# Optimization experiments

Hardware: AMD Instinct MI355X
Metric: run time of the kernel (lower is better)

The kernel has to match this reference:

```python
"""Hybrid bidirectional encoder layer (Griffin-style gated parallel branches).

Per layer (adaLN conditioning from c on every sub-layer):
  1. macaron half-step SwiGLU FFN (pre-RMSNorm, residual weight 1/2)
  2. token mixing: one combined input projection, columns partitioned into
       [Fourier channel groups | MLA q-latent | MLA kv-latent | MLA rotary key | 2 branch gates]
     branch A: real part of 2-D DFT over (positions, group channels) per channel group, linear map to D_MODEL
     branch B: multi-head latent attention (low-rank q and kv, decoupled shared rotary key), bidirectional,
               swept over 128-query blocks, projected to D_MODEL
     merge: per-channel sigmoid gates (one per branch) from the normalised input, sum, one output projection
  3. macaron half-step SwiGLU FFN
Final RMSNorm.

Inputs: x (BATCH, SEQ, D_MODEL) f32, c (BATCH, D_MODEL) f32, positions (BATCH, SEQ) int32,
per-layer weights stacked on a leading DEPTH axis. Output: (BATCH, SEQ, D_MODEL).
"""
import jax, jax.numpy as jnp
from jax import lax

D_MODEL = 1024
BATCH = 4
SEQ = 8192
DEPTH = 1

FOURIER_GROUPS = 4
FOURIER_WIDTH = D_MODEL // 2
FOURIER_GROUP_DIM = FOURIER_WIDTH // FOURIER_GROUPS
MLA_HEADS = 8
QK_NOPE_DIM = 64
QK_ROPE_DIM = 32
V_HEAD_DIM = (D_MODEL // 2) // MLA_HEADS
Q_LORA_RANK = 384
KV_LORA_RANK = 256
Q_BLOCK = 128
ROPE_THETA = 10000.0
D_FF = 2816
NORM_EPS = 1e-6
N_ADA = 9
W_IN_COLS = FOURIER_WIDTH + Q_LORA_RANK + KV_LORA_RANK + QK_ROPE_DIM + 2 * D_MODEL
SPLIT_1 = FOURIER_WIDTH
SPLIT_2 = SPLIT_1 + Q_LORA_RANK
SPLIT_3 = SPLIT_2 + KV_LORA_RANK
SPLIT_4 = SPLIT_3 + QK_ROPE_DIM


def rms_norm(x, g):
    x32 = x.astype(jnp.float32)
    y = x32 * lax.rsqrt(jnp.mean(x32 * x32, axis=-1, keepdims=True) + NORM_EPS)
    return (y * g.astype(jnp.float32)).astype(x.dtype)


def modulate(h, shift, scale):
    return h * (1 + scale[:, None, :]) + shift[:, None, :]


def swiglu(h, w_gate, w_up, w_down):
    return (jax.nn.silu(h @ w_gate) * (h @ w_up)) @ w_down


def rope_tables(positions):
    half = QK_ROPE_DIM // 2
    inv_freq = 1.0 / (ROPE_THETA ** (jnp.arange(half, dtype=jnp.float32) * 2.0 / QK_ROPE_DIM))
    ang = positions.astype(jnp.float32)[..., None] * inv_freq
    return jnp.cos(ang), jnp.sin(ang)


def apply_rope(x, cos, sin):
    x32 = x.astype(jnp.float32)
    x1, x2 = jnp.split(x32, 2, axis=-1)
    out = jnp.concatenate([x1 * cos - x2 * sin, x2 * cos + x1 * sin], axis=-1)
    return out.astype(x.dtype)


def fourier_mix(u):
    b, s, _ = u.shape
    ug = u.reshape(b, s, FOURIER_GROUPS, FOURIER_GROUP_DIM).astype(jnp.float32)
    f = jnp.fft.fft2(ug, axes=(1, 3), norm="ortho").real
    return f.reshape(b, s, FOURIER_WIDTH).astype(u.dtype)


def mla_attention(q_lat, kv_lat, k_rope, positions, q_norm, w_q_up, kv_norm, w_kv_up):
    b, s, _ = q_lat.shape
    q = (rms_norm(q_lat, q_norm) @ w_q_up).reshape(b, s, MLA_HEADS, QK_NOPE_DIM + QK_ROPE_DIM)
    kv = (rms_norm(kv_lat, kv_norm) @ w_kv_up).reshape(b, s, MLA_HEADS, QK_NOPE_DIM + V_HEAD_DIM)
    q_nope, q_rot = q[..., :QK_NOPE_DIM], q[..., QK_NOPE_DIM:]
    k_nope, v = kv[..., :QK_NOPE_DIM], kv[..., QK_NOPE_DIM:]
    cos, sin = rope_tables(positions)
    q_rot = apply_rope(q_rot, cos[:, :, None, :], sin[:, :, None, :])
    k_rot = apply_rope(k_rope, cos, sin)
    sm_scale = (QK_NOPE_DIM + QK_ROPE_DIM) ** -0.5
    q_nope = q_nope * sm_scale
    q_rot = q_rot * sm_scale
    n_blk = s // Q_BLOCK
    qn_b = q_nope.reshape(b, n_blk, Q_BLOCK, MLA_HEADS, QK_NOPE_DIM).transpose(1, 0, 2, 3, 4)
    qr_b = q_rot.reshape(b, n_blk, Q_BLOCK, MLA_HEADS, QK_ROPE_DIM).transpose(1, 0, 2, 3, 4)

    def attend(blk):
        qn_i, qr_i = blk
        scores = (jnp.einsum('bqhd,bkhd->bhqk', qn_i, k_nope)
                  + jnp.einsum('bqhr,bkr->bhqk', qr_i, k_rot))
        p = jax.nn.softmax(scores.astype(jnp.float32), axis=-1).astype(v.dtype)
        return jnp.einsum('bhqk,bkhd->bqhd', p, v)

    o = lax.map(attend, (qn_b, qr_b))
    return o.transpose(1, 0, 2, 3, 4).reshape(b, s, MLA_HEADS * V_HEAD_DIM)


def setup_inputs(seed: int = 0) -> dict:
    key = jax.random.key(seed)
    ks = jax.random.split(key, 24)
    f32 = jnp.float32

    def w(k, shape, fan_in, gain=1.0):
        return (jax.random.normal(k, shape, f32) * (gain * fan_in ** -0.5)).astype(f32)

    def gain(k, shape):
        return 1.0 + 0.02 * jax.random.normal(k, shape, f32)

    L, D = DEPTH, D_MODEL
    x = jax.random.normal(ks[0], (BATCH, SEQ, D), f32)
    c = jax.random.normal(ks[1], (BATCH, D), f32)
    offs = jax.random.randint(ks[2], (BATCH, 1), 0, 1024, dtype=jnp.int32)
    positions = (offs + jnp.arange(SEQ, dtype=jnp.int32)[None, :]).astype(jnp.int32)
    return {
        "x": x,
        "c": c,
        "positions": positions,
        "ada_w": w(ks[3], (L, D, N_ADA * D), D, 0.2),
        "ada_b": 0.02 * jax.random.normal(ks[4], (L, N_ADA * D), f32),
        "ffn1_norm": gain(ks[5], (L, D)),
        "ffn1_w_gate": w(ks[6], (L, D, D_FF), D),
        "ffn1_w_up": w(ks[7], (L, D, D_FF), D),
        "ffn1_w_down": w(ks[8], (L, D_FF, D), D_FF),
        "mix_norm": gain(ks[9], (L, D)),
        "w_in": w(ks[10], (L, D, W_IN_COLS), D),
        "q_norm": gain(ks[11], (L, Q_LORA_RANK)),
        "w_q_up": w(ks[12], (L, Q_LORA_RANK, MLA_HEADS * (QK_NOPE_DIM + QK_ROPE_DIM)), Q_LORA_RANK),
        "kv_norm": gain(ks[13], (L, KV_LORA_RANK)),
        "w_kv_up": w(ks[14], (L, KV_LORA_RANK, MLA_HEADS * (QK_NOPE_DIM + V_HEAD_DIM)), KV_LORA_RANK),
        "w_fourier_out": w(ks[15], (L, FOURIER_WIDTH, D), FOURIER_WIDTH),
        "w_mla_out": w(ks[16], (L, MLA_HEADS * V_HEAD_DIM, D), MLA_HEADS * V_HEAD_DIM),
        "w_out": w(ks[17], (L, D, D), D),
        "ffn2_norm": gain(ks[18], (L, D)),
        "ffn2_w_gate": w(ks[19], (L, D, D_FF), D),
        "ffn2_w_up": w(ks[20], (L, D, D_FF), D),
        "ffn2_w_down": w(ks[21], (L, D_FF, D), D_FF),
        "final_norm": gain(ks[22], (D,)),
    }


def reference(x, c, positions, ada_w, ada_b, ffn1_norm, ffn1_w_gate, ffn1_w_up, ffn1_w_down,
              mix_norm, w_in, q_norm, w_q_up, kv_norm, w_kv_up, w_fourier_out, w_mla_out, w_out,
              ffn2_norm, ffn2_w_gate, ffn2_w_up, ffn2_w_down, final_norm):
    c_act = jax.nn.silu(c)
    for l in range(DEPTH):
        mod = c_act @ ada_w[l] + ada_b[l]
        (sh1, sc1, g1, sh2, sc2, g2, sh3, sc3, g3) = jnp.split(mod, N_ADA, axis=-1)

        h = modulate(rms_norm(x, ffn1_norm[l]), sh1, sc1)
        x = x + 0.5 * g1[:, None, :] * swiglu(h, ffn1_w_gate[l], ffn1_w_up[l], ffn1_w_down[l])

        h = modulate(rms_norm(x, mix_norm[l]), sh2, sc2)
        z = h @ w_in[l]
        u_f, q_lat, kv_lat, k_rope, gate_logits = jnp.split(
            z, [SPLIT_1, SPLIT_2, SPLIT_3, SPLIT_4], axis=-1)
        y_a = fourier_mix(u_f) @ w_fourier_out[l]
        y_b = mla_attention(q_lat, kv_lat, k_rope, positions, q_norm[l], w_q_up[l],
                            kv_norm[l], w_kv_up[l]) @ w_mla_out[l]
        gate_a, gate_b = jnp.split(jax.nn.sigmoid(gate_logits), 2, axis=-1)
        y = (gate_a * y_a + gate_b * y_b) @ w_out[l]
        x = x + g2[:, None, :] * y

        h = modulate(rms_norm(x, ffn2_norm[l]), sh3, sc3)
        x = x + 0.5 * g3[:, None, :] * swiglu(h, ffn2_w_gate[l], ffn2_w_up[l], ffn2_w_down[l])
    return rms_norm(x, final_norm)
```

## Files before the change

kernel.hip:

```cpp
#include <hip/hip_runtime.h>
#include <cstdio>
#include <cstdint>

#define LAS __attribute__((address_space(3)))
#define GAS __attribute__((address_space(1)))
typedef unsigned short bf16_t;
typedef short bf16x8 __attribute__((ext_vector_type(8)));
typedef short s16x4 __attribute__((ext_vector_type(4)));
typedef float f32x4 __attribute__((ext_vector_type(4)));
typedef float f32x2 __attribute__((ext_vector_type(2)));
typedef float f32x16 __attribute__((ext_vector_type(16)));
typedef unsigned u32x4 __attribute__((ext_vector_type(4)));
typedef unsigned u32x2 __attribute__((ext_vector_type(2)));

#ifndef MK_SINGLE
#define MK_SINGLE 1
#endif

constexpr int BATCH = 4, SEQ = 8192, DM = 1024, MTOK = BATCH * SEQ, DFF = 2816, NADA = 9 * DM;
constexpr int NWIN = 3840;
constexpr int QLR = 384, KVLR = 256, NQ = 768, NKV = 1024, ZLW = 768;
constexpr float NORM_EPS = 1e-6f;
constexpr float SCQ = 0.10206207261596575f * 1.4426950408889634f;

// ... 150 lines not shown
    if constexpr (ALIGN_EPI) { if (wr == 1) PG8_BAR; }
  }
  PG8_WAIT_V(0);
  if constexpr (!ALIGN_EPI) { if (wr == 0) PG8_BAR; }
  PG8_BAR;
#undef PG8_SA
#undef PG8_SB
#undef PG8_STAGE
#undef PG8_LDA
#undef PG8_LDB
#undef PG8_MMA
#undef PG8_WAIT_V
#undef PG8_WAIT_L
#undef PG8_BAR
#undef PG8_SCHED
}

typedef f32x4 Acc[2][2][4][2];
struct EpiSwiglu { static constexpr bool PERM = true; bf16_t* O;
  __device__ __forceinline__ void operator()(const Acc& acc, const Unit& u, int wr, int wc, int fr, int fq) const {
    const int row0 = u.pm * BM + wr * 64 + fr, col0 = u.pn * 128 + wc * 32 + 8 * fq;
#pragma unroll
    for (int ai = 0; ai < 2; ++ai)
#pragma unroll
      for (int m = 0; m < 4; ++m) { bf16_t* p = O + (size_t)(row0 + ai * HALF + m * 16) * DFF + col0; f32x4 r[2];
#pragma unroll
        for (int n = 0; n < 2; ++n)
#pragma unroll
          for (int j = 0; j < 4; ++j) { const float gv = acc[ai][0][m][n][j], uv = acc[ai][1][m][n][j]; r[n][j] = gv * fast_sigmoid(gv) * uv; }
        *(u32x4*)p = pack8(r[0], r[1]); }
  }
};
struct EpiResid { static constexpr bool PERM = false; const float* base; float* out; const float* gvec; float coef;
  __device__ __forceinline__ void operator()(const Acc& acc, const Unit& u, int wr, int wc, int fr, int fq) const {
    const int row0 = u.pm * BM + wr * 64 + fr, col0 = u.pn * BM + wc * 32 + 4 * fq; const float* g = gvec + (size_t)(u.pm >> 5) * NADA;
    f32x4 gv[2][2];
#pragma unroll
    for (int bj = 0; bj < 2; ++bj)
#pragma unroll
      for (int n = 0; n < 2; ++n) gv[bj][n] = *(const f32x4*)(g + col0 + bj * HALF + n * 16) * coef;
#pragma unroll
    for (int ai = 0; ai < 2; ++ai)
#pragma unroll
      for (int m = 0; m < 4; ++m) { const size_t off = (size_t)(row0 + ai * HALF + m * 16) * DM + col0;
#pragma unroll
        for (int bj = 0; bj < 2; ++bj)
#pragma unroll
          for (int n = 0; n < 2; ++n) { const f32x4 b = *(const f32x4*)(base + off + bj * HALF + n * 16); *(f32x4*)(out + off + bj * HALF + n * 16) = b + gv[bj][n] * acc[ai][bj][m][n]; } }
  }
};
struct EpiWin { static constexpr bool PERM = true; bf16_t *V, *GATES, *ZL, *KR; float *rsq_q, *rsq_kv; const float* rope;
  __device__ __forceinline__ void operator()(const Acc& acc, const Unit& u, int wr, int wc, int fr, int fq) const {
    const int row0 = u.pm * BM + wr * 64 + fr, cw = wc * 32 + 8 * fq;
    if (u.pn < 4) {
#pragma unroll
      for (int ai = 0; ai < 2; ++ai)
#pragma unroll
        for (int m = 0; m < 4; ++m)
#pragma unroll
          for (int bj = 0; bj < 2; ++bj) *(u32x4*)(V + (size_t)(row0 + ai * HALF + m * 16) * 1024 + u.pn * 256 + bj * HALF + cw) = pack8(acc[ai][bj][m][0], acc[ai][bj][m][1]);
    } else if (u.pn < 12) {
#pragma unroll
      for (int ai = 0; ai < 2; ++ai)
#pragma unroll
        for (int m = 0; m < 4; ++m)
#pragma unroll
          for (int bj = 0; bj < 2; ++bj) { f32x4 a = acc[ai][bj][m][0], b = acc[ai][bj][m][1];
#pragma unroll
            for (int j = 0; j < 4; ++j) { a[j] = fast_sigmoid(a[j]); b[j] = fast_sigmoid(b[j]); }
            *(u32x4*)(GATES + (size_t)(row0 + ai * HALF + m * 16) * 2048 + (u.pn - 4) * 256 + bj * HALF + cw) = pack8(a, b); }
    } else {
#pragma unroll
      for (int bj = 0; bj < 2; ++bj) { const int zc0 = (u.pn - 12) * 256 + bj * HALF;
        if (zc0 < 640) { float* rsq = zc0 < 384 ? rsq_q : rsq_kv;
#pragma unroll
          for (int ai = 0; ai < 2; ++ai)
#pragma unroll
            for (int m = 0; m < 4; ++m) { const int row = row0 + ai * HALF + m * 16; const f32x4 a = acc[ai][bj][m][0], b = acc[ai][bj][m][1];
              *(u32x4*)(ZL + (size_t)row * ZLW + zc0 + cw) = pack8(a, b);
              float ss = (a[0] * a[0] + a[1] * a[1]) + (a[2] * a[2] + a[3] * a[3]) + (b[0] * b[0] + b[1] * b[1]) + (b[2] * b[2] + b[3] * b[3]);
              ss += __shfl_xor(ss, 16); ss += __shfl_xor(ss, 32);
              if (fq == 0) __hip_atomic_fetch_add(rsq + row, ss, __ATOMIC_RELAXED, __HIP_MEMORY_SCOPE_AGENT); }
        } else if (wc == 0) {
#pragma unroll
          for (int ai = 0; ai < 2; ++ai)
#pragma unroll
            for (int m = 0; m < 4; ++m) { const int row = row0 + ai * HALF + m * 16; const f32x4 a = acc[ai][bj][m][0], b = acc[ai][bj][m][1];
              const f32x4 cs = *(const f32x4*)(rope + (size_t)row * 32 + 4 * fq), sn = *(const f32x4*)(rope + (size_t)row * 32 + 16 + 4 * fq);
              f32x4 oa, ob;
              oa[0] = a[0] * cs[0] - a[1] * sn[0]; oa[1] = a[1] * cs[0] + a[0] * sn[0]; oa[2] = a[2] * cs[1] - a[3] * sn[1]; oa[3] = a[3] * cs[1] + a[2] * sn[1];
              ob[0] = b[0] * cs[2] - b[1] * sn[2]; ob[1] = b[1] * cs[2] + b[0] * sn[2]; ob[2] = b[2] * cs[3] - b[3] * sn[3]; ob[3] = b[3] * cs[3] + b[2] * sn[3];
              *(u32x4*)(KR + (size_t)row * 32 + 8 * fq) = pack8(oa, ob); }
        }
      }
    }
  }
};
struct EpiQ { static constexpr bool PERM = true; bf16_t* Q; const float* rsq; const float* rope;
  __device__ __forceinline__ void operator()(const Acc& acc, const Unit& u, int wr, int wc, int fr, int fq) const {
    const int row0 = u.pm * BM + wr * 64 + fr;
#pragma unroll
    for (int ai = 0; ai < 2; ++ai)
#pragma unroll
      for (int m = 0; m < 4; ++m) { const unsigned row = (unsigned)(row0 + ai * HALF + m * 16); const float rs = rsqrtf(rsq[row] * (1.0f / QLR) + NORM_EPS);
#pragma unroll
        for (int bj = 0; bj < 2; ++bj) { const unsigned c0 = (unsigned)(u.pn * BM + bj * HALF + wc * 32 + 8 * fq), d = c0 % 96u;
          f32x4 a = acc[ai][bj][m][0] * rs, b = acc[ai][bj][m][1] * rs;
          if (d >= 64u) { const unsigned j0 = (d - 64u) >> 1; const f32x4 cs = *(const f32x4*)(rope + (row * 32u + j0)), sn = *(const f32x4*)(rope + (row * 32u + 16u + j0));
            f32x4 oa, ob;
            oa[0] = a[0] * cs[0] - a[1] * sn[0]; oa[1] = a[1] * cs[0] + a[0] * sn[0]; oa[2] = a[2] * cs[1] - a[3] * sn[1]; oa[3] = a[3] * cs[1] + a[2] * sn[1];
            ob[0] = b[0] * cs[2] - b[1] * sn[2]; ob[1] = b[1] * cs[2] + b[0] * sn[2]; ob[2] = b[2] * cs[3] - b[3] * sn[3]; ob[3] = b[3] * cs[3] + b[2] * sn[3];
            a = oa; b = ob; }
          *(u32x4*)(Q + (row * (unsigned)NQ + c0)) = pack8(a, b);
          asm volatile("" ::: "memory"); } }
  }
};
struct EpiKV { static constexpr bool PERM = true; bf16_t* KV; const float* rsq;
  __device__ __forceinline__ void operator()(const Acc& acc, const Unit& u, int wr, int wc, int fr, int fq) const {
    const int row0 = u.pm * BM + wr * 64 + fr;
#pragma unroll
    for (int ai = 0; ai < 2; ++ai)
#pragma unroll
      for (int m = 0; m < 4; ++m) { const int row = row0 + ai * HALF + m * 16; const float rs = rsqrtf(rsq[row] * (1.0f / KVLR) + NORM_EPS);
#pragma unroll
        for (int bj = 0; bj < 2; ++bj) { const int c0 = u.pn * BM + bj * HALF + wc * 32 + 8 * fq;
          *(u32x4*)(KV + (size_t)row * NKV + c0) = pack8(acc[ai][bj][m][0] * rs, acc[ai][bj][m][1] * rs); } }
  }
};
template <bool ADD, int GOFF> struct EpiMerge { static constexpr bool PERM = true; bf16_t* YM; const bf16_t* G;
  __device__ __forceinline__ void operator()(const Acc& acc, const Unit& u, int wr, int wc, int fr, int fq) const {
    const int row0 = u.pm * BM + wr * 64 + fr;
#pragma unroll
    for (int ai = 0; ai < 2; ++ai)
#pragma unroll
      for (int m = 0; m < 4; ++m) { const int row = row0 + ai * HALF + m * 16;
#pragma unroll
        for (int bj = 0; bj < 2; ++bj) { const int c0 = u.pn * BM + bj * HALF + wc * 32 + 8 * fq;
          const u32x4 gw = *(const u32x4*)(G + (size_t)row * 2048 + GOFF + c0);
          f32x4 a = acc[ai][bj][m][0], b = acc[ai][bj][m][1];
#ifndef DBG_NOGATE
          a[0] *= bf_lo(gw.x); a[1] *= bf_hi(gw.x); a[2] *= bf_lo(gw.y); a[3] *= bf_hi(gw.y); b[0] *= bf_lo(gw.z); b[1] *= bf_hi(gw.z); b[2] *= bf_lo(gw.w); b[3] *= bf_hi(gw.w);
#else
          a[0] += 1e-30f * bf_lo(gw.x);
#endif
          bf16_t* p = YM + (size_t)row * DM + c0;
          if (ADD) { const u32x4 t = *(const u32x4*)p;
            a[0] += bf_lo(t.x); a[1] += bf_hi(t.x); a[2] += bf_lo(t.y); a[3] += bf_hi(t.y); b[0] += bf_lo(t.z); b[1] += bf_hi(t.z); b[2] += bf_lo(t.w); b[3] += bf_hi(t.w); }
          *(u32x4*)p = pack8(a, b); } }
  }
};
}

namespace attn {
constexpr int SHM_V = 64 * 64 * 2, SHM_K = 64 * 256, LDS_BYTES = 2 * SHM_V + 2 * SHM_K + 8 * 64 * 4;
constexpr float THRL = 11.5f;
#define KSWZ(row, colB) ((row) * 256 + ((colB) ^ (((row) & 7) << 4)))
__device__ __forceinline__ int crow(int r, int hi) { return (r & 3) + 8 * (r >> 2) + 4 * hi; }
typedef short v4i16_t __attribute__((ext_vector_type(4)));
__device__ __forceinline__ s16x4 vtr(const LAS unsigned char* p) { return __builtin_bit_cast(s16x4, __builtin_amdgcn_ds_read_tr16_b64_v4i16((LAS v4i16_t*)p)); }
__device__ __forceinline__ int swap23(int k) { return (k & ~0xC) | ((k & 4) << 1) | ((k & 8) >> 1); }
__device__ __forceinline__ int v_rd_base(int lane) { return ((lane & 3) << 3) | (((lane >> 2) & 3) << 6) | (((lane >> 4) & 1) << 5) | (((lane >> 5) & 1) << 8); }
template <int NB> __device__ __forceinline__ int t_st(int k, int n) { const int kk = swap23(k); return ((kk >> 3) * NB + (n >> 5)) * 512 + ((kk & 7) * 32 + (n & 31)) * 2; }
template <int NB> __device__ __forceinline__ bf16x8 t_frag(const LAS unsigned char* base, int ks, int nb) {
  const s16x4 l = vtr(base + nb * 512 + ks * (1024 * NB)), h = vtr(base + nb * 512 + ks * (1024 * NB) + 512 * NB);
  return (bf16x8){l[0], l[1], l[2], l[3], h[0], h[1], h[2], h[3]};
}
template <int NB> __device__ __forceinline__ int t_stn(int k, int n) { return ((k >> 3) * NB + (n >> 5)) * 512 + ((k & 7) * 32 + (n & 31)) * 2; }
template <bool FIRST> __device__ __forceinline__ float partialSM(f32x16& p0, f32x16& p1, float& mhat, f32x16& negm) {
  float a = fmaxf(fmaxf(p0[0], p0[1]), p0[2]), b = fmaxf(fmaxf(p1[0], p1[1]), p1[2]);
#pragma unroll
  for (int r = 3; r < 15; r += 2) { a = fmaxf(fmaxf(a, p0[r]), p0[r + 1]); b = fmaxf(fmaxf(b, p1[r]), p1[r + 1]); }
  float pmax = fmaxf(fmaxf(a, b), fmaxf(p0[15], p1[15]));
  { auto rr = __builtin_amdgcn_permlane32_swap(__float_as_uint(pmax), __float_as_uint(pmax), false, false);
    pmax = fmaxf(__uint_as_float(rr[0]), __uint_as_float(rr[1])); }
  float alpha = 1.f;
  if (FIRST || !__builtin_expect(__all(pmax <= THRL), 1)) {
    const float dl = FIRST ? pmax : fmaxf(pmax, 0.f);
    mhat += dl;
#pragma unroll
    for (int r = 0; r < 16; ++r) { p0[r] -= dl; p1[r] -= dl; negm[r] = -mhat; }
    if (!FIRST) alpha = __builtin_amdgcn_exp2f(-dl);
  }
#pragma unroll
  for (int r = 0; r < 16; ++r) p0[r] = __builtin_amdgcn_exp2f(p0[r]);
  return alpha;
}
__device__ __forceinline__ void finishSM(f32x16& p0, f32x16& p1, bf16x8& pa0, bf16x8& pa1, bf16x8& pa2, bf16x8& pa3) {
#pragma unroll
  for (int r = 0; r < 16; ++r) p1[r] = __builtin_amdgcn_exp2f(p1[r]);
#define PK8(P, BASE, OUT) do { u32x4 w = {cvt_pk_bf16(P[BASE + 0], P[BASE + 1]), cvt_pk_bf16(P[BASE + 2], P[BASE + 3]), cvt_pk_bf16(P[BASE + 4], P[BASE + 5]), cvt_pk_bf16(P[BASE + 6], P[BASE + 7])}; \
    OUT = __builtin_bit_cast(bf16x8, w); } while (0)
  PK8(p0, 0, pa0); PK8(p0, 8, pa1); PK8(p1, 0, pa2); PK8(p1, 8, pa3);
#undef PK8
}
__device__ __forceinline__ void qkt(f32x16& p0, f32x16& p1, const LAS unsigned char* Ks, const bf16x8* qr, const f32x16& negm, int r32, int hi) {
#pragma unroll
  for (int d0 = 0; d0 < 6; ++d0) { const int cb = (d0 * 16 + hi * 8) * 2;
    const bf16x8 b0 = *(const LAS bf16x8*)(Ks + KSWZ(r32, cb));
    const bf16x8 b1 = *(const LAS bf16x8*)(Ks + KSWZ(32 + r32, cb));
    if (d0 == 0) { p0 = __builtin_amdgcn_mfma_f32_32x32x16_bf16(b0, qr[0], negm, 0, 0, 0); p1 = __builtin_amdgcn_mfma_f32_32x32x16_bf16(b1, qr[0], negm, 0, 0, 0); }
    else { p0 = __builtin_amdgcn_mfma_f32_32x32x16_bf16(b0, qr[d0], p0, 0, 0, 0); p1 = __builtin_amdgcn_mfma_f32_32x32x16_bf16(b1, qr[d0], p1, 0, 0, 0); } }
}
__device__ __forceinline__ void pv2(f32x16* o, f32x16& ol, const LAS unsigned char* vb, bf16x8 pa0, bf16x8 pa1, bf16x8 pa2, bf16x8 pa3) {
  const bf16x8 ones = {0x3F80, 0x3F80, 0x3F80, 0x3F80, 0x3F80, 0x3F80, 0x3F80, 0x3F80};
#pragma unroll
  for (int d0 = 0; d0 < 2; ++d0) {
    const bf16x8 v0 = t_frag<2>(vb, 0, d0), v1 = t_frag<2>(vb, 1, d0), v2 = t_frag<2>(vb, 2, d0), v3 = t_frag<2>(vb, 3, d0);
    o[d0] = __builtin_amdgcn_mfma_f32_32x32x16_bf16(pa0, v0, o[d0], 0, 0, 0);
    o[d0] = __builtin_amdgcn_mfma_f32_32x32x16_bf16(pa1, v1, o[d0], 0, 0, 0);
    o[d0] = __builtin_amdgcn_mfma_f32_32x32x16_bf16(pa2, v2, o[d0], 0, 0, 0);
    o[d0] = __builtin_amdgcn_mfma_f32_32x32x16_bf16(pa3, v3, o[d0], 0, 0, 0);
  }
  ol = __builtin_amdgcn_mfma_f32_32x32x16_bf16(pa0, ones, ol, 0, 0, 0);
  ol = __builtin_amdgcn_mfma_f32_32x32x16_bf16(pa1, ones, ol, 0, 0, 0);
  ol = __builtin_amdgcn_mfma_f32_32x32x16_bf16(pa2, ones, ol, 0, 0, 0);
  ol = __builtin_amdgcn_mfma_f32_32x32x16_bf16(pa3, ones, ol, 0, 0, 0);
}
__device__ __forceinline__ unsigned f2bf(float f) { unsigned u = __float_as_uint(f); return (u + 0x7fffu + ((u >> 16) & 1u)) >> 16; }

__device__ __forceinline__ void attn_unit(int b, int h, int qb, const bf16_t* Q, const bf16_t* KV, const bf16_t* KR, bf16_t* O, LAS unsigned char* lds, const int wid) {
  const int lane = fresh_lane(), tid = wid * 64 + lane, r32 = lane & 31, hi = lane >> 5;
  LAS unsigned char* V_lds = lds; LAS unsigned char* K_lds = lds + 2 * SHM_V;
  LAS float* ws = (LAS float*)(lds + 2 * SHM_V + 2 * SHM_K) + wid * 64; LAS float* li_l = ws; LAS float* al_l = ws + 32;
  float mhat = 0.f; f32x16 o[2] = {}; f32x16 ol = {}; f32x16 negm = {}; bf16x8 qr[6];
  const size_t tok0 = (size_t)b * SEQ;
  const bf16_t* Qw = Q + (tok0 + qb * 256 + wid * 32 + r32) * NQ + h * 96 + hi * 8;
#pragma unroll
  for (int d0 = 0; d0 < 6; ++d0) qr[d0] = *(const bf16x8*)(Qw + d0 * 16);
  const int srow = tid >> 3, sch = tid & 7;
  const bf16_t* kp = KV + (tok0 + srow) * NKV + h * 128 + sch * 8; const bf16_t* vp = kp + 64; const bf16_t* rp = KR + (tok0 + srow) * 32 + sch * 4;
  const int kst = KSWZ(srow, sch * 16), vst = t_stn<2>(srow, sch * 8), rst = KSWZ(srow, 128 + (sch >> 1) * 16) + (sch & 1) * 8;
  const LAS unsigned char* vb0 = V_lds + v_rd_base(lane);
  bf16x8 ksA, vsA, ksB, vsB; u32x2 rsA, rsB;
#define SLOAD(S, k0) do { ks##S = *(const bf16x8*)(kp + (size_t)(k0) * NKV); vs##S = *(const bf16x8*)(vp + (size_t)(k0) * NKV); rs##S = *(const u32x2*)(rp + (size_t)(k0) * 32); } while (0)
#define SWRITE(bf, S) do { *(LAS bf16x8*)(K_lds + (bf) * SHM_K + kst) = ks##S; *(LAS bf16x8*)(V_lds + (bf) * SHM_V + vst) = vs##S; *(LAS u32x2*)(K_lds + (bf) * SHM_K + rst) = rs##S; } while (0)
#define SWAIT() asm volatile("s_waitcnt vmcnt(3)" ::: "memory")
#define RESC(a) do { if (__any((a) != 1.f)) { if (hi == 0) al_l[r32] = (a); LDS_WAIT(); \
    _Pragma("unroll") for (int r = 0; r < 16; ++r) { const float f_ = al_l[crow(r, hi)]; o[0][r] *= f_; o[1][r] *= f_; ol[r] *= f_; } } } while (0)
#define SBAR() __builtin_amdgcn_sched_barrier(0)
  f32x16 pA0, pA1, pB0, pB1; float alpha; constexpr int NT = SEQ / 64;
  int ka[4];
#pragma unroll
  for (int j = 0; j < 4; ++j) ka[j] = KSWZ(r32, j * 32 + hi * 16);
  const bf16x8 ones = {0x3F80, 0x3F80, 0x3F80, 0x3F80, 0x3F80, 0x3F80, 0x3F80, 0x3F80};
  bf16x8 kfA0, kfA1, kfB0, kfB1, kfC0, kfC1, vf0, vf1, vf2, vf3, wf0, wf1, wf2, wf3; u32x4 pw0, pw1, pw2, pw3;
#define KRD(S, d0, KB) do { kf##S##0 = *(const LAS bf16x8*)((KB) + ka[(d0) & 3] + ((d0) >> 2) * 128); kf##S##1 = *(const LAS bf16x8*)((KB) + ka[(d0) & 3] + ((d0) >> 2) * 128 + 8192); } while (0)
#define MF(A, B, C) __builtin_amdgcn_mfma_f32_32x32x16_bf16(A, B, C, 0, 0, 0)
#define PKW(P, B) (u32x4){cvt_pk_bf16(P[B], P[B + 1]), cvt_pk_bf16(P[B + 2], P[B + 3]), cvt_pk_bf16(P[B + 4], P[B + 5]), cvt_pk_bf16(P[B + 6], P[B + 7])}
#define PAF(k) __builtin_bit_cast(bf16x8, pw##k)
#define PIN(x) asm volatile("" : "+v"(x))
#define EX3(X, B) do { X[B] = __builtin_amdgcn_exp2f(X[B]); X[B + 1] = __builtin_amdgcn_exp2f(X[B + 1]); X[B + 2] = __builtin_amdgcn_exp2f(X[B + 2]); PIN(X); } while (0)
#define EX2(X, B) do { X[B] = __builtin_amdgcn_exp2f(X[B]); X[B + 1] = __builtin_amdgcn_exp2f(X[B + 1]); PIN(X); } while (0)
#define PHASE_A(C0, C1, P0, P1, KB, VB, PREV) do { \
    KRD(A, 0, KB); KRD(B, 1, KB); SBAR(); \
    C0 = MF(kfA0, qr[0], negm); if (PREV) vf0 = t_frag<2>(VB, 0, 0); SBAR(); \
    C1 = MF(kfA1, qr[0], negm); KRD(C, 2, KB); SBAR(); \
    C0 = MF(kfB0, qr[1], C0); if (PREV) vf1 = t_frag<2>(VB, 1, 0); SBAR(); \
    C1 = MF(kfB1, qr[1], C1); KRD(A, 3, KB); SBAR(); \
    C0 = MF(kfC0, qr[2], C0); if (PREV) { vf2 = t_frag<2>(VB, 2, 0); pw0 = PKW(P0, 0); PIN(pw0); } SBAR(); \
    C1 = MF(kfC1, qr[2], C1); KRD(B, 4, KB); SBAR(); \
    C0 = MF(kfA0, qr[3], C0); if (PREV) { vf3 = t_frag<2>(VB, 3, 0); pw1 = PKW(P0, 8); PIN(pw1); } SBAR(); \
    C1 = MF(kfA1, qr[3], C1); KRD(C, 5, KB); SBAR(); \
    C0 = MF(kfB0, qr[4], C0); if (PREV) { pw2 = PKW(P1, 0); PIN(pw2); } SBAR(); \
    C1 = MF(kfB1, qr[4], C1); SBAR(); \
    C0 = MF(kfC0, qr[5], C0); if (PREV) { pw3 = PKW(P1, 8); PIN(pw3); } SBAR(); \
    C1 = MF(kfC1, qr[5], C1); SBAR(); } while (0)
#define DECIDE(C0, C1, FIRST) do { \
    float a_ = fmaxf(fmaxf(C0[0], C0[1]), C0[2]), b_ = fmaxf(fmaxf(C1[0], C1[1]), C1[2]); \
    _Pragma("unroll") for (int r = 3; r < 15; r += 2) { a_ = fmaxf(fmaxf(a_, C0[r]), C0[r + 1]); b_ = fmaxf(fmaxf(b_, C1[r]), C1[r + 1]); } \
    float pmax = fmaxf(fmaxf(a_, b_), fmaxf(C0[15], C1[15])); \
    { auto rr = __builtin_amdgcn_permlane32_swap(__float_as_uint(pmax), __float_as_uint(pmax), false, false); pmax = fmaxf(__uint_as_float(rr[0]), __uint_as_float(rr[1])); } \
    alpha = 1.f; \
    if ((FIRST) || !__builtin_expect(__all(pmax <= THRL), 1)) { const float dl = (FIRST) ? pmax : fmaxf(pmax, 0.f); mhat += dl; \
      _Pragma("unroll") for (int r = 0; r < 16; ++r) { C0[r] -= dl; C1[r] -= dl; negm[r] = -mhat; } \
      if (!(FIRST)) alpha = __builtin_amdgcn_exp2f(-dl); } SBAR(); } while (0)
#define PHASE_B(C0, C1, VB) do { \
    o[0] = MF(PAF(0), vf0, o[0]); EX3(C0, 0); wf0 = t_frag<2>(VB, 0, 1); SBAR(); \
    o[0] = MF(PAF(1), vf1, o[0]); EX3(C0, 3); wf1 = t_frag<2>(VB, 1, 1); SBAR(); \
    o[0] = MF(PAF(2), vf2, o[0]); EX3(C0, 6); wf2 = t_frag<2>(VB, 2, 1); SBAR(); \
    o[0] = MF(PAF(3), vf3, o[0]); EX3(C0, 9); wf3 = t_frag<2>(VB, 3, 1); SBAR(); \
    ol = MF(PAF(0), ones, ol); EX3(C0, 12); SBAR(); \
    ol = MF(PAF(1), ones, ol); C0[15] = __builtin_amdgcn_exp2f(C0[15]); PIN(C0); EX2(C1, 0); SBAR(); \
    ol = MF(PAF(2), ones, ol); EX3(C1, 2); SBAR(); \
    ol = MF(PAF(3), ones, ol); EX3(C1, 5); SBAR(); \
    o[1] = MF(PAF(0), wf0, o[1]); EX2(C1, 8); SBAR(); \
    o[1] = MF(PAF(1), wf1, o[1]); EX2(C1, 10); SBAR(); \
    o[1] = MF(PAF(2), wf2, o[1]); EX2(C1, 12); SBAR(); \
    o[1] = MF(PAF(3), wf3, o[1]); EX2(C1, 14); SBAR(); } while (0)
#define EXALL(C0, C1) do { _Pragma("unroll") for (int r = 0; r < 16; ++r) { C0[r] = __builtin_amdgcn_exp2f(C0[r]); C1[r] = __builtin_amdgcn_exp2f(C1[r]); } } while (0)
  const LAS unsigned char* Kb0 = K_lds; const LAS unsigned char* Kb1 = K_lds + SHM_K; const LAS unsigned char* Vb0 = vb0; const LAS unsigned char* Vb1 = vb0 + SHM_V;
  SLOAD(A, 0); VM_WAIT(); SWRITE(0, A); __syncthreads();
  PHASE_A(pA0, pA1, pA0, pA1, Kb0, Vb0, false); DECIDE(pA0, pA1, true); EXALL(pA0, pA1);
  SLOAD(B, 64); SLOAD(A, 128);
  SWAIT(); SWRITE(1, B); __syncthreads();
  for (int j = 1; j + 1 < NT; j += 2) {
    SBAR(); PHASE_A(pB0, pB1, pA0, pA1, Kb1, Vb0, true);
    SLOAD(B, (j + 2) * 64); SBAR();
    DECIDE(pB0, pB1, false); PHASE_B(pB0, pB1, Vb0);
    __syncthreads(); SWAIT(); SWRITE(0, A);
    RESC(alpha); __syncthreads();
    SBAR(); PHASE_A(pA0, pA1, pB0, pB1, Kb0, Vb1, true);
    if (j + 3 < NT) SLOAD(A, (j + 3) * 64); SBAR();
    DECIDE(pA0, pA1, false); PHASE_B(pA0, pA1, Vb1);
    __syncthreads(); SWAIT(); SWRITE(1, B);
    RESC(alpha); __syncthreads();
  }
  SBAR(); PHASE_A(pB0, pB1, pA0, pA1, Kb1, Vb0, true);
  DECIDE(pB0, pB1, false); PHASE_B(pB0, pB1, Vb0);
  RESC(alpha);
  pw0 = PKW(pB0, 0); pw1 = PKW(pB0, 8); pw2 = PKW(pB1, 0); pw3 = PKW(pB1, 8);
  pv2(o, ol, Vb1, PAF(0), PAF(1), PAF(2), PAF(3));
#undef KRD
#undef MF
#undef PKW
#undef PAF
#undef EX3
#undef PIN
#undef EX2
#undef PHASE_A
#undef DECIDE
#undef PHASE_B
#undef EXALL
  float rli[16];
#pragma unroll
  for (int r = 0; r < 16; ++r) rli[r] = __builtin_amdgcn_rcpf(ol[r]);
  bf16_t* Ow = O + (tok0 + qb * 256 + wid * 32) * 512 + h * 64;
#pragma unroll
  for (int r = 0; r < 16; ++r) { const int orow = crow(r, hi);
#pragma unroll
    for (int d0 = 0; d0 < 2; ++d0) Ow[(size_t)orow * 512 + d0 * 32 + r32] = (bf16_t)f2bf(o[d0][r] * rli[r]); }
  VM_WAIT(); __syncthreads();
#undef SLOAD
#undef SWRITE
#undef SWAIT
#undef RESC
#undef SBAR
}
}

namespace fft {
using attn::crow; using attn::t_st; using attn::t_frag; using attn::v_rd_base; using attn::f2bf;
__device__ __forceinline__ int am64(int row, int k) { return row * 128 + ((((k >> 3) ^ (row & 7))) << 4) + (k & 7) * 2; }
__device__ __forceinline__ int am128(int row, int k) { return row * 256 + ((((k >> 3) ^ (row & 15))) << 4) + (k & 7) * 2; }
constexpr int T_OFF = 0, A_OFF = 65536, TWL_OFF = 65536 + 24576;
__device__ __forceinline__ void stage1(const bf16_t* V, bf16_t* Y, const bf16_t* c64  , const float* tw, LAS unsigned char* lds, int first, int stride, const int wid) {
  const int lane = fresh_lane(), tid = wid * 64 + lane, r32 = lane & 31, hi = lane >> 5;
  LAS unsigned char* T = lds + T_OFF; LAS unsigned char* A = lds + A_OFF; LAS f32x2* twl = (LAS f32x2*)(lds + TWL_OFF);
#pragma unroll
  for (int i = 0; i < 3; ++i) { const int idx = tid + 512 * i, mi = idx >> 9, ch = idx & 511, row = ch >> 3, kc = ch & 7;
    *(LAS u32x4*)(A + mi * 8192 + am64(row, kc * 8)) = *(const u32x4*)(c64 + mi * 4096 + row * 64 + kc * 8); }
  u32x4 st[8];
#define F1_LOAD(u) do { const int b_ = (u) >> 8, b2_ = ((u) >> 1) & 127, hf_ = (u) & 1; \
    _Pragma("unroll") for (int i = 0; i < 8; ++i) { const int idx = tid + 512 * i, a = idx >> 6, n = (idx & 63) * 8; const int gcol = (n < 256) ? hf_ * 256 + n : 512 + hf_ * 256 + (n - 256); \
      st[i] = *(const u32x4*)(V + ((size_t)b_ * SEQ + 128 * a + b2_) * 1024 + gcol); } } while (0)
  int u = first; if (u >= 1024) return;
  F1_LOAD(u);
  for (;;) {
    const int b = u >> 8, b2 = (u >> 1) & 127, hf = u & 1;
#pragma unroll
    for (int i = 0; i < 8; ++i) { const int idx = tid + 512 * i, a = idx >> 6, n = (idx & 63) * 8; *(LAS u32x4*)(T + t_st<16>(a, n)) = st[i]; }
    if (tid < 64) twl[tid] = *(const f32x2*)(tw + ((size_t)tid * 128 + b2) * 2);
    __syncthreads();
    const int un = u + stride; if (un < 1024) F1_LOAD(un);
    const LAS unsigned char* tb = T + v_rd_base(lane);
    {
      asm volatile("" ::: "memory");
      const int nbr = wid, nbi = 8 + wid;
      f32x16 ar[2] = {}, ai[2] = {};
#pragma unroll
      for (int ks = 0; ks < 4; ++ks) {
        const bf16x8 Br = t_frag<16>(tb, ks, nbr), Bi = t_frag<16>(tb, ks, nbi);
#pragma unroll
        for (int mb = 0; mb < 2; ++mb) { const int off = am64(32 * mb + r32, 16 * ks + 8 * hi);
          const bf16x8 Ac = *(const LAS bf16x8*)(A + off), As = *(const LAS bf16x8*)(A + 8192 + off), An = *(const LAS bf16x8*)(A + 16384 + off);
          ar[mb] = __builtin_amdgcn_mfma_f32_32x32x16_bf16(Ac, Br, ar[mb], 0, 0, 0); ar[mb] = __builtin_amdgcn_mfma_f32_32x32x16_bf16(As, Bi, ar[mb], 0, 0, 0);
          ai[mb] = __builtin_amdgcn_mfma_f32_32x32x16_bf16(Ac, Bi, ai[mb], 0, 0, 0); ai[mb] = __builtin_amdgcn_mfma_f32_32x32x16_bf16(An, Br, ai[mb], 0, 0, 0); }
      }
      const int colr = hf * 256 + 32 * wid + r32;
#pragma unroll
      for (int mb = 0; mb < 2; ++mb)
#pragma unroll
        for (int r = 0; r < 16; ++r) { const int c = 32 * mb + crow(r, hi); const f32x2 t = twl[c]; const float yr = ar[mb][r], yi = ai[mb][r];
          bf16_t* dst = Y + (((size_t)b * 64 + c) * 128 + b2) * 1024 + colr;
          dst[0] = (bf16_t)f2bf(yr * t.x + yi * t.y); dst[512] = (bf16_t)f2bf(yi * t.x - yr * t.y); }
    }
    __syncthreads();
    if (un >= 1024) break; u = un;
  }
#undef F1_LOAD
}
__device__ __forceinline__ void stage2(const bf16_t* Y, bf16_t* F, const bf16_t* c128  , LAS unsigned char* lds, int first, int stride, const int wid) {
  const int lane = fresh_lane(), tid = wid * 64 + lane, r32 = lane & 31, hi = lane >> 5;
  LAS unsigned char* T = lds + T_OFF; LAS unsigned char* A = lds + A_OFF;
#pragma unroll
  for (int i = 0; i < 8; ++i) { const int idx = tid + 512 * i, mi = idx >> 11, ch = idx & 2047, row = ch >> 4, kc = ch & 15;
    *(LAS u32x4*)(A + mi * 32768 + am128(row, kc * 8)) = *(const u32x4*)(c128 + mi * 16384 + row * 128 + kc * 8); }
  u32x4 st[8];
#define F2_LOAD(u) do { const int b_ = (u) >> 8, c_ = ((u) >> 2) & 63, qt_ = (u) & 3; \
    _Pragma("unroll") for (int i = 0; i < 8; ++i) { const int idx = tid + 512 * i, row = idx >> 5, n = (idx & 31) * 8; const int gcol = (n < 128) ? qt_ * 128 + n : 512 + qt_ * 128 + (n - 128); \
      st[i] = *(const u32x4*)(Y + (((size_t)b_ * 64 + c_) * 128 + row) * 1024 + gcol); } } while (0)
  int u = first; if (u >= 1024) return;
  F2_LOAD(u);
  for (;;) {
    const int b = u >> 8, c = (u >> 2) & 63, qt = u & 3;
#pragma unroll
    for (int i = 0; i < 8; ++i) { const int idx = tid + 512 * i, row = idx >> 5, n = (idx & 31) * 8; *(LAS u32x4*)(T + t_st<8>(row, n)) = st[i]; }
    __syncthreads();
    const int un = u + stride; if (un < 1024) F2_LOAD(un);
    const LAS unsigned char* tb = T + v_rd_base(lane);
    const int nb = wid & 3, mh = wid >> 2;
    asm volatile("" ::: "memory");
    f32x16 acc[2] = {};
#pragma unroll
    for (int ks = 0; ks < 8; ++ks) {
      const bf16x8 Br = t_frag<8>(tb, ks, nb), Bi = t_frag<8>(tb, ks, 4 + nb);
#pragma unroll
      for (int mb = 0; mb < 2; ++mb) { const int off = am128(64 * mh + 32 * mb + r32, 16 * ks + 8 * hi);
        const bf16x8 Ac = *(const LAS bf16x8*)(A + off), As = *(const LAS bf16x8*)(A + 32768 + off);
        acc[mb] = __builtin_amdgcn_mfma_f32_32x32x16_bf16(Ac, Br, acc[mb], 0, 0, 0); acc[mb] = __builtin_amdgcn_mfma_f32_32x32x16_bf16(As, Bi, acc[mb], 0, 0, 0); }
    }
#pragma unroll
    for (int mb = 0; mb < 2; ++mb)
#pragma unroll
      for (int r = 0; r < 16; ++r) { const int d = 64 * mh + 32 * mb + crow(r, hi);
        F[((size_t)b * SEQ + c + 64 * d) * 512 + qt * 128 + 32 * nb + r32] = (bf16_t)f2bf(acc[mb][r]); }
    __syncthreads();
    if (un >= 1024) break; u = un;
  }
#undef F2_LOAD
}
}

#define XB_TMO      128
#define XB_XCNT(j)  (256  + 64 * (j))
#define XB_XSUB(j)  (1280 + 64 * (j))
#define XB_XGEN(j)  (2304 + 64 * (j))
#define XB_TOP      3328
#define XB_TOPGEN   3392
#define XCD_BAR_WORDS 3456
#define XB_SPIN_CAP (1u << 18)
__device__ __forceinline__ unsigned xb_ld(unsigned* p)              { return __hip_atomic_load(p, __ATOMIC_RELAXED, __HIP_MEMORY_SCOPE_AGENT); }
__device__ __forceinline__ unsigned xb_add(unsigned* p, unsigned v) { return __hip_atomic_fetch_add(p, v, __ATOMIC_RELAXED, __HIP_MEMORY_SCOPE_AGENT); }
__device__ __forceinline__ unsigned xb_xcc_id() { return (unsigned)__builtin_amdgcn_s_getreg((3 << 11) | 20) & 0xFu; }
#define XB_SPIN(cond, bar) do { unsigned _sp = 0; while (cond) { __builtin_amdgcn_s_sleep(1); \
    if ((++_sp & 255u) == 0u) { if (xb_ld(&(bar)[XB_TMO])) break; if (_sp > XB_SPIN_CAP) { atomicAdd(&(bar)[XB_TMO], 1u); break; } } } } while (0)
struct XcdBarrier { unsigned* bar; unsigned x; volatile LAS unsigned* st; };
__device__ __forceinline__ XcdBarrier xcd_barrier_post(unsigned* bar, volatile LAS unsigned* st) {
  XcdBarrier b; b.bar = bar; b.x = xb_xcc_id(); b.st = st;
  if (threadIdx.x == 0) (void)xb_add(&bar[XB_XCNT(b.x)], 1u);
  return b;
}
__device__ __forceinline__ void xcd_barrier_complete(unsigned* bar, unsigned x, unsigned& nloc, unsigned& nx) {
  const unsigned G = gridDim.x * gridDim.y * gridDim.z;
  unsigned sum, cnt, mine, sp = 0u;
  for (;;) {
    sum = 0u; cnt = 0u; mine = 0u;
#pragma unroll
    for (unsigned j = 0; j < 16; ++j) { const unsigned c = xb_ld(&bar[XB_XCNT(j)]); sum += c; cnt += (c > 0u) ? 1u : 0u; mine = (j == x) ? c : mine; }
    if (sum == G) break;
    __builtin_amdgcn_s_sleep(1);
    if ((++sp & 255u) == 0u) { if (xb_ld(&bar[XB_TMO])) break; if (sp > XB_SPIN_CAP) { atomicAdd(&bar[XB_TMO], 1u); break; } }
  }
  nloc = mine > 0u ? mine : 1u; nx = cnt > 0u ? cnt : 1u;
}
__device__ __forceinline__ void xcd_barrier(const XcdBarrier& b) {
  asm volatile("s_waitcnt vmcnt(0)" ::: "memory");
  __syncthreads();
  if (threadIdx.x == 0) {
    unsigned* bar = b.bar;
    __builtin_amdgcn_s_waitcnt(0);
    unsigned nloc = b.st[0], nx = b.st[1];
    if (nloc == 0u) { xcd_barrier_complete(bar, b.x, nloc, nx); b.st[0] = nloc; b.st[1] = nx; }
    const unsigned old = xb_add(&bar[XB_XSUB(b.x)], 1u);
    const unsigned gen = old / nloc;
    if (old + 1u == (gen + 1u) * nloc) {
      __builtin_amdgcn_fence(__ATOMIC_RELEASE, "agent");
      asm volatile("s_waitcnt vmcnt(0)" ::: "memory");
      const unsigned og = xb_add(&bar[XB_TOP], 1u);
      const unsigned tg = og / nx;
      if (og + 1u == (tg + 1u) * nx) xb_add(&bar[XB_TOPGEN], 1u);
      else XB_SPIN(xb_ld(&bar[XB_TOPGEN]) == tg, bar);
      __builtin_amdgcn_fence(__ATOMIC_ACQUIRE, "agent");
      xb_add(&bar[XB_XGEN(b.x)], 1u);
      asm volatile("s_waitcnt vmcnt(0)" ::: "memory");
    } else {
      XB_SPIN(xb_ld(&bar[XB_XGEN(b.x)]) == gen, bar);
      __builtin_amdgcn_fence(__ATOMIC_ACQUIRE, "agent");
// ... 250 lines not shown
```

Measured before the change: 2.566 ms.

## Triple-buffer attention K/V tiles with one barrier per step and interleaved softmax

Replaces the two-buffer, two-barrier-per-tile K/V staging loop in the MLA attention with a three-buffer ring. The next tile is loaded and written to LDS within the same step, so each step needs only one __syncthreads. The row-sum MFMAs against the ones vector move into the max-reduction phase so they overlap the max computation, and the exp work is rebalanced to four per PV MFMA. The K swizzle widens to 16 rows and addressing uses byte offsets with XOR. This costs more LDS, which may reduce occupancy, and makes each step's fresh load exposed within that step instead of prefetched two tiles ahead.

```diff
diff --git a/kernel.hip b/kernel.hip
--- a/kernel.hip
+++ b/kernel.hip
@@ -326,9 +326,9 @@
 }
 
 namespace attn {
-constexpr int SHM_V = 64 * 64 * 2, SHM_K = 64 * 256, LDS_BYTES = 2 * SHM_V + 2 * SHM_K + 8 * 64 * 4;
+constexpr int SHM_V = 64 * 64 * 2, SHM_K = 64 * 256, NBUF = 3, LDS_BYTES = NBUF * SHM_V + NBUF * SHM_K + 8 * 64 * 4;
 constexpr float THRL = 11.5f;
-#define KSWZ(row, colB) ((row) * 256 + ((colB) ^ (((row) & 7) << 4)))
+#define KSWZ(row, colB) ((row) * 256 + ((colB) ^ (((row) & 15) << 4)))
 __device__ __forceinline__ int crow(int r, int hi) { return (r & 3) + 8 * (r >> 2) + 4 * hi; }
 typedef short v4i16_t __attribute__((ext_vector_type(4)));
 __device__ __forceinline__ s16x4 vtr(const LAS unsigned char* p) { return __builtin_bit_cast(s16x4, __builtin_amdgcn_ds_read_tr16_b64_v4i16((LAS v4i16_t*)p)); }
@@ -394,37 +394,35 @@
 
 __device__ __forceinline__ void attn_unit(int b, int h, int qb, const bf16_t* Q, const bf16_t* KV, const bf16_t* KR, bf16_t* O, LAS unsigned char* lds, const int wid) {
   const int lane = fresh_lane(), tid = wid * 64 + lane, r32 = lane & 31, hi = lane >> 5;
-  LAS unsigned char* V_lds = lds; LAS unsigned char* K_lds = lds + 2 * SHM_V;
-  LAS float* ws = (LAS float*)(lds + 2 * SHM_V + 2 * SHM_K) + wid * 64; LAS float* li_l = ws; LAS float* al_l = ws + 32;
+  LAS unsigned char* V_lds = lds; LAS unsigned char* K_lds = lds + NBUF * SHM_V;
+  LAS float* ws = (LAS float*)(lds + NBUF * SHM_V + NBUF * SHM_K) + wid * 64; LAS float* al_l = ws + 32;
   float mhat = 0.f; f32x16 o[2] = {}; f32x16 ol = {}; f32x16 negm = {}; bf16x8 qr[6];
   const size_t tok0 = (size_t)b * SEQ;
   const bf16_t* Qw = Q + (tok0 + qb * 256 + wid * 32 + r32) * NQ + h * 96 + hi * 8;
 #pragma unroll
   for (int d0 = 0; d0 < 6; ++d0) qr[d0] = *(const bf16x8*)(Qw + d0 * 16);
   const int srow = tid >> 3, sch = tid & 7;
-  const bf16_t* kp = KV + (tok0 + srow) * NKV + h * 128 + sch * 8; const bf16_t* vp = kp + 64; const bf16_t* rp = KR + (tok0 + srow) * 32 + sch * 4;
+  const char* kvb = (const char*)(KV + tok0 * NKV + h * 128); const char* krb = (const char*)(KR + tok0 * 32);
+  const unsigned koff = (unsigned)(srow * NKV + sch * 8) * 2u, roff = (unsigned)(srow * 32 + sch * 4) * 2u;
   const int kst = KSWZ(srow, sch * 16), vst = t_stn<2>(srow, sch * 8), rst = KSWZ(srow, 128 + (sch >> 1) * 16) + (sch & 1) * 8;
   const LAS unsigned char* vb0 = V_lds + v_rd_base(lane);
-  bf16x8 ksA, vsA, ksB, vsB; u32x2 rsA, rsB;
-#define SLOAD(S, k0) do { ks##S = *(const bf16x8*)(kp + (size_t)(k0) * NKV); vs##S = *(const bf16x8*)(vp + (size_t)(k0) * NKV); rs##S = *(const u32x2*)(rp + (size_t)(k0) * 32); } while (0)
+  bf16x8 ksA, vsA; u32x2 rsA;
+#define SLOAD(S, k0) do { const char* kt_ = kvb + (size_t)(k0) * (NKV * 2); ks##S = *(const bf16x8*)(kt_ + koff); vs##S = *(const bf16x8*)(kt_ + koff + 128); rs##S = *(const u32x2*)(krb + (size_t)(k0) * 64 + roff); } while (0)
 #define SWRITE(bf, S) do { *(LAS bf16x8*)(K_lds + (bf) * SHM_K + kst) = ks##S; *(LAS bf16x8*)(V_lds + (bf) * SHM_V + vst) = vs##S; *(LAS u32x2*)(K_lds + (bf) * SHM_K + rst) = rs##S; } while (0)
-#define SWAIT() asm volatile("s_waitcnt vmcnt(3)" ::: "memory")
 #define RESC(a) do { if (__any((a) != 1.f)) { if (hi == 0) al_l[r32] = (a); LDS_WAIT(); \
     _Pragma("unroll") for (int r = 0; r < 16; ++r) { const float f_ = al_l[crow(r, hi)]; o[0][r] *= f_; o[1][r] *= f_; ol[r] *= f_; } } } while (0)
 #define SBAR() __builtin_amdgcn_sched_barrier(0)
   f32x16 pA0, pA1, pB0, pB1; float alpha; constexpr int NT = SEQ / 64;
-  int ka[4];
-#pragma unroll
-  for (int j = 0; j < 4; ++j) ka[j] = KSWZ(r32, j * 32 + hi * 16);
+  const int ka0 = KSWZ(r32, hi * 16);
   const bf16x8 ones = {0x3F80, 0x3F80, 0x3F80, 0x3F80, 0x3F80, 0x3F80, 0x3F80, 0x3F80};
   bf16x8 kfA0, kfA1, kfB0, kfB1, kfC0, kfC1, vf0, vf1, vf2, vf3, wf0, wf1, wf2, wf3; u32x4 pw0, pw1, pw2, pw3;
-#define KRD(S, d0, KB) do { kf##S##0 = *(const LAS bf16x8*)((KB) + ka[(d0) & 3] + ((d0) >> 2) * 128); kf##S##1 = *(const LAS bf16x8*)((KB) + ka[(d0) & 3] + ((d0) >> 2) * 128 + 8192); } while (0)
+#define KRD(S, d0, KB) do { const int a_ = ka0 ^ ((d0) << 5); kf##S##0 = *(const LAS bf16x8*)((KB) + a_); kf##S##1 = *(const LAS bf16x8*)((KB) + a_ + 8192); } while (0)
 #define MF(A, B, C) __builtin_amdgcn_mfma_f32_32x32x16_bf16(A, B, C, 0, 0, 0)
 #define PKW(P, B) (u32x4){cvt_pk_bf16(P[B], P[B + 1]), cvt_pk_bf16(P[B + 2], P[B + 3]), cvt_pk_bf16(P[B + 4], P[B + 5]), cvt_pk_bf16(P[B + 6], P[B + 7])}
 #define PAF(k) __builtin_bit_cast(bf16x8, pw##k)
 #define PIN(x) asm volatile("" : "+v"(x))
-#define EX3(X, B) do { X[B] = __builtin_amdgcn_exp2f(X[B]); X[B + 1] = __builtin_amdgcn_exp2f(X[B + 1]); X[B + 2] = __builtin_amdgcn_exp2f(X[B + 2]); PIN(X); } while (0)
-#define EX2(X, B) do { X[B] = __builtin_amdgcn_exp2f(X[B]); X[B + 1] = __builtin_amdgcn_exp2f(X[B + 1]); PIN(X); } while (0)
+#define EX4(X, B) do { X[B] = __builtin_amdgcn_exp2f(X[B]); X[B + 1] = __builtin_amdgcn_exp2f(X[B + 1]); X[B + 2] = __builtin_amdgcn_exp2f(X[B + 2]); X[B + 3] = __builtin_amdgcn_exp2f(X[B + 3]); PIN(X); } while (0)
+#define MX3(a, b, c) fmaxf(fmaxf(a, b), c)
 #define PHASE_A(C0, C1, P0, P1, KB, VB, PREV) do { \
     KRD(A, 0, KB); KRD(B, 1, KB); SBAR(); \
     C0 = MF(kfA0, qr[0], negm); if (PREV) vf0 = t_frag<2>(VB, 0, 0); SBAR(); \
@@ -439,62 +437,64 @@
     C1 = MF(kfB1, qr[4], C1); SBAR(); \
     C0 = MF(kfC0, qr[5], C0); if (PREV) { pw3 = PKW(P1, 8); PIN(pw3); } SBAR(); \
     C1 = MF(kfC1, qr[5], C1); SBAR(); } while (0)
-#define DECIDE(C0, C1, FIRST) do { \
-    float a_ = fmaxf(fmaxf(C0[0], C0[1]), C0[2]), b_ = fmaxf(fmaxf(C1[0], C1[1]), C1[2]); \
-    _Pragma("unroll") for (int r = 3; r < 15; r += 2) { a_ = fmaxf(fmaxf(a_, C0[r]), C0[r + 1]); b_ = fmaxf(fmaxf(b_, C1[r]), C1[r + 1]); } \
-    float pmax = fmaxf(fmaxf(a_, b_), fmaxf(C0[15], C1[15])); \
+#define ONES_DECIDE(C0, C1, PREV, FIRST) do { float m0_, m1_, m2_, m3_; \
+    if (PREV) ol = MF(PAF(0), ones, ol); m0_ = MX3(MX3(C0[0], C0[1], C0[2]), MX3(C0[3], C0[4], C0[5]), fmaxf(C0[6], C0[7])); PIN(m0_); SBAR(); \
+    if (PREV) ol = MF(PAF(1), ones, ol); m1_ = MX3(MX3(C0[8], C0[9], C0[10]), MX3(C0[11], C0[12], C0[13]), fmaxf(C0[14], C0[15])); PIN(m1_); SBAR(); \
+    if (PREV) ol = MF(PAF(2), ones, ol); m2_ = MX3(MX3(C1[0], C1[1], C1[2]), MX3(C1[3], C1[4], C1[5]), fmaxf(C1[6], C1[7])); PIN(m2_); SBAR(); \
+    if (PREV) ol = MF(PAF(3), ones, ol); m3_ = MX3(MX3(C1[8], C1[9], C1[10]), MX3(C1[11], C1[12], C1[13]), fmaxf(C1[14], C1[15])); PIN(m3_); SBAR(); \
+    float pmax = fmaxf(fmaxf(m0_, m1_), fmaxf(m2_, m3_)); \
     { auto rr = __builtin_amdgcn_permlane32_swap(__float_as_uint(pmax), __float_as_uint(pmax), false, false); pmax = fmaxf(__uint_as_float(rr[0]), __uint_as_float(rr[1])); } \
     alpha = 1.f; \
     if ((FIRST) || !__builtin_expect(__all(pmax <= THRL), 1)) { const float dl = (FIRST) ? pmax : fmaxf(pmax, 0.f); mhat += dl; \
       _Pragma("unroll") for (int r = 0; r < 16; ++r) { C0[r] -= dl; C1[r] -= dl; negm[r] = -mhat; } \
       if (!(FIRST)) alpha = __builtin_amdgcn_exp2f(-dl); } SBAR(); } while (0)
 #define PHASE_B(C0, C1, VB) do { \
-    o[0] = MF(PAF(0), vf0, o[0]); EX3(C0, 0); wf0 = t_frag<2>(VB, 0, 1); SBAR(); \
-    o[0] = MF(PAF(1), vf1, o[0]); EX3(C0, 3); wf1 = t_frag<2>(VB, 1, 1); SBAR(); \
-    o[0] = MF(PAF(2), vf2, o[0]); EX3(C0, 6); wf2 = t_frag<2>(VB, 2, 1); SBAR(); \
-    o[0] = MF(PAF(3), vf3, o[0]); EX3(C0, 9); wf3 = t_frag<2>(VB, 3, 1); SBAR(); \
-    ol = MF(PAF(0), ones, ol); EX3(C0, 12); SBAR(); \
-    ol = MF(PAF(1), ones, ol); C0[15] = __builtin_amdgcn_exp2f(C0[15]); PIN(C0); EX2(C1, 0); SBAR(); \
-    ol = MF(PAF(2), ones, ol); EX3(C1, 2); SBAR(); \
-    ol = MF(PAF(3), ones, ol); EX3(C1, 5); SBAR(); \
-    o[1] = MF(PAF(0), wf0, o[1]); EX2(C1, 8); SBAR(); \
-    o[1] = MF(PAF(1), wf1, o[1]); EX2(C1, 10); SBAR(); \
-    o[1] = MF(PAF(2), wf2, o[1]); EX2(C1, 12); SBAR(); \
-    o[1] = MF(PAF(3), wf3, o[1]); EX2(C1, 14); SBAR(); } while (0)
+    o[0] = MF(PAF(0), vf0, o[0]); EX4(C0, 0); wf0 = t_frag<2>(VB, 0, 1); SBAR(); \
+    o[0] = MF(PAF(1), vf1, o[0]); EX4(C0, 4); wf1 = t_frag<2>(VB, 1, 1); SBAR(); \
+    o[0] = MF(PAF(2), vf2, o[0]); EX4(C0, 8); wf2 = t_frag<2>(VB, 2, 1); SBAR(); \
+    o[0] = MF(PAF(3), vf3, o[0]); EX4(C0, 12); wf3 = t_frag<2>(VB, 3, 1); SBAR(); \
+    o[1] = MF(PAF(0), wf0, o[1]); EX4(C1, 0); SBAR(); \
+    o[1] = MF(PAF(1), wf1, o[1]); EX4(C1, 4); SBAR(); \
+    o[1] = MF(PAF(2), wf2, o[1]); EX4(C1, 8); SBAR(); \
+    o[1] = MF(PAF(3), wf3, o[1]); EX4(C1, 12); SBAR(); } while (0)
 #define EXALL(C0, C1) do { _Pragma("unroll") for (int r = 0; r < 16; ++r) { C0[r] = __builtin_amdgcn_exp2f(C0[r]); C1[r] = __builtin_amdgcn_exp2f(C1[r]); } } while (0)
-  const LAS unsigned char* Kb0 = K_lds; const LAS unsigned char* Kb1 = K_lds + SHM_K; const LAS unsigned char* Vb0 = vb0; const LAS unsigned char* Vb1 = vb0 + SHM_V;
+#define KBUF(i) (K_lds + (i) * SHM_K)
+#define VBUF(i) (vb0 + (i) * SHM_V)
+#define STEP(C0, C1, P0, P1, T, KS, VS, WS) do { \
+    SBAR(); if ((T) + 1 < NT) SLOAD(A, ((T) + 1) * 64); SBAR(); \
+    PHASE_A(C0, C1, P0, P1, KBUF(KS), VBUF(VS), true); \
+    ONES_DECIDE(C0, C1, true, false); PHASE_B(C0, C1, VBUF(VS)); \
+    if ((T) + 1 < NT) SWRITE(WS, A); \
+    RESC(alpha); __syncthreads(); } while (0)
   SLOAD(A, 0); VM_WAIT(); SWRITE(0, A); __syncthreads();
-  PHASE_A(pA0, pA1, pA0, pA1, Kb0, Vb0, false); DECIDE(pA0, pA1, true); EXALL(pA0, pA1);
-  SLOAD(B, 64); SLOAD(A, 128);
-  SWAIT(); SWRITE(1, B); __syncthreads();
-  for (int j = 1; j + 1 < NT; j += 2) {
-    SBAR(); PHASE_A(pB0, pB1, pA0, pA1, Kb1, Vb0, true);
-    SLOAD(B, (j + 2) * 64); SBAR();
-    DECIDE(pB0, pB1, false); PHASE_B(pB0, pB1, Vb0);
-    __syncthreads(); SWAIT(); SWRITE(0, A);
-    RESC(alpha); __syncthreads();
-    SBAR(); PHASE_A(pA0, pA1, pB0, pB1, Kb0, Vb1, true);
-    if (j + 3 < NT) SLOAD(A, (j + 3) * 64); SBAR();
-    DECIDE(pA0, pA1, false); PHASE_B(pA0, pA1, Vb1);
-    __syncthreads(); SWAIT(); SWRITE(1, B);
-    RESC(alpha); __syncthreads();
-  }
-  SBAR(); PHASE_A(pB0, pB1, pA0, pA1, Kb1, Vb0, true);
-  DECIDE(pB0, pB1, false); PHASE_B(pB0, pB1, Vb0);
-  RESC(alpha);
+  SLOAD(A, 64);
+  PHASE_A(pA0, pA1, pA0, pA1, KBUF(0), VBUF(0), false); ONES_DECIDE(pA0, pA1, false, true); EXALL(pA0, pA1);
+  SWRITE(1, A); __syncthreads();
+  for (int j = 1; j + 5 < NT; j += 6) {
+    STEP(pB0, pB1, pA0, pA1, j,     1, 0, 2);
+    STEP(pA0, pA1, pB0, pB1, j + 1, 2, 1, 0);
+    STEP(pB0, pB1, pA0, pA1, j + 2, 0, 2, 1);
+    STEP(pA0, pA1, pB0, pB1, j + 3, 1, 0, 2);
+    STEP(pB0, pB1, pA0, pA1, j + 4, 2, 1, 0);
+    STEP(pA0, pA1, pB0, pB1, j + 5, 0, 2, 1);
+  }
+  STEP(pB0, pB1, pA0, pA1, NT - 1, 1, 0, 2);
   pw0 = PKW(pB0, 0); pw1 = PKW(pB0, 8); pw2 = PKW(pB1, 0); pw3 = PKW(pB1, 8);
-  pv2(o, ol, Vb1, PAF(0), PAF(1), PAF(2), PAF(3));
+  pv2(o, ol, VBUF(1), PAF(0), PAF(1), PAF(2), PAF(3));
 #undef KRD
 #undef MF
 #undef PKW
 #undef PAF
-#undef EX3
 #undef PIN
-#undef EX2
+#undef EX4
+#undef MX3
 #undef PHASE_A
-#undef DECIDE
+#undef ONES_DECIDE
 #undef PHASE_B
 #undef EXALL
+#undef KBUF
+#undef VBUF
+#undef STEP
   float rli[16];
 #pragma unroll
   for (int r = 0; r < 16; ++r) rli[r] = __builtin_amdgcn_rcpf(ol[r]);
@@ -506,7 +506,6 @@
   VM_WAIT(); __syncthreads();
 #undef SLOAD
 #undef SWRITE
-#undef SWAIT
 #undef RESC
 #undef SBAR
 }
```

Measured after the change: 2.489 ms. -3.0%, faster.
